# Performance work log

Measured on AMD Instinct MI355X. Metric: run time of the kernel, lower is better.

Reference implementation:

```python
import jax, jax.numpy as jnp
from jax import lax

D_MODEL = 1024
BATCH = 16
SEQ = 2048
DEPTH = 4
DEC_BATCH = 32
DEC_SEQ = 32
PAST_LEN = 4096

CHUNK = 64
Q_BLOCK = 128
GMLP_CHUNK = 128
D_A = D_MODEL // 4
N_A_HEADS = 4
A_HEAD = D_A // N_A_HEADS
D_B = D_MODEL // 2
N_B_HEADS = 8
V_DIM = D_B // N_B_HEADS
NOPE_DIM = 64
ROPE_DIM = 32
Q_LORA = 384
KV_LORA = 256
ROPE_THETA = 10000.0
ATTN_SCALE = (NOPE_DIM + ROPE_DIM) ** -0.5
D_C = D_MODEL // 4
N_C_BLOCKS = 4
C_HEAD = D_C // N_C_BLOCKS
LRU_CONV = 4
LRU_C = 8.0
D_MIX = D_A + D_B + D_C
IN_SPLITS = (D_A, D_A, Q_LORA, KV_LORA, ROPE_DIM, D_C, D_C)
D_IN = sum(IN_SPLITS)
D_FF = 2816
FFN_CONV = 3
ALPHA = (2.0 * DEPTH) ** 0.25
BETA = (8.0 * DEPTH) ** -0.25
LN_EPS = 1e-5
RMS_EPS = 1e-6


def _split_points(sizes):
    pts, acc = [], 0
    for s in sizes[:-1]:
        acc += s
        pts.append(acc)
    return pts


def layer_norm(x, g, b):
    xf = x.astype(jnp.float32)
    mu = jnp.mean(xf, axis=-1, keepdims=True)
    var = jnp.mean(jnp.square(xf - mu), axis=-1, keepdims=True)
    return ((xf - mu) * lax.rsqrt(var + LN_EPS) * g + b).astype(x.dtype)


def rms_norm(x, g):
    xf = x.astype(jnp.float32)
    ms = jnp.mean(jnp.square(xf), axis=-1, keepdims=True)
    return (xf * lax.rsqrt(ms + RMS_EPS) * g).astype(x.dtype)


def apply_rope(x, pos):
    r = x.shape[-1]
    inv = 1.0 / (ROPE_THETA ** (jnp.arange(0, r, 2, dtype=jnp.float32) / r))
    ang = pos.astype(jnp.float32)[:, None] * inv[None, :]
    cos = jnp.cos(ang)[None, :, None, :]
    sin = jnp.sin(ang)[None, :, None, :]
    xf = x.astype(jnp.float32)
    x1, x2 = xf[..., : r // 2], xf[..., r // 2:]
    return jnp.concatenate([x1 * cos - x2 * sin, x1 * sin + x2 * cos], axis=-1).astype(x.dtype)


def causal_dwconv(x, prev, w, b):
    k = w.shape[0]
    t = x.shape[1]
    xp = jnp.concatenate([prev.astype(x.dtype), x], axis=1)
    y = b + xp[:, 0:t] * w[0]
    for j in range(1, k):
        y = y + xp[:, j:j + t] * w[j]
    return y, xp[:, t:]


def gmlp_spatial_gate(u, v, w_s, b_s):
    bsz, t, _ = v.shape
    ln = min(t, GMLP_CHUNK)
    n = t // ln
    w = jnp.tril(w_s[:, :ln, :ln])
    vb = v.reshape(bsz, n, ln, N_A_HEADS, A_HEAD)
    s = jnp.einsum('hij,bnjhd->bnihd', w, vb) + b_s[:, :ln].T[None, None, :, :, None]
    return u * s.reshape(bsz, t, D_A)


def mla_prompt_attention(q_nope, q_rope, k_nope, k_rope, v):
    bsz, t, h, _ = q_nope.shape
    nb = t // Q_BLOCK
    kchunk = jnp.arange(t) // CHUNK
    neg = jnp.finfo(jnp.float32).min

    def block(args):
        qn, qr, qc = args
        s = (jnp.einsum('bqhd,bkhd->bhqk', qn, k_nope)
             + jnp.einsum('bqhr,bkr->bhqk', qr, k_rope)).astype(jnp.float32) * ATTN_SCALE
        s = jnp.where(kchunk[None, :] <= qc[:, None], s, neg)
        p = jax.nn.softmax(s, axis=-1).astype(v.dtype)
        return jnp.einsum('bhqk,bkhd->bqhd', p, v)

    qn_b = q_nope.reshape(bsz, nb, Q_BLOCK, h, NOPE_DIM).swapaxes(0, 1)
    qr_b = q_rope.reshape(bsz, nb, Q_BLOCK, h, ROPE_DIM).swapaxes(0, 1)
    qc_b = (jnp.arange(t) // CHUNK).reshape(nb, Q_BLOCK)
    out = lax.map(block, (qn_b, qr_b, qc_b))
    return out.swapaxes(0, 1).reshape(bsz, t, h, V_DIM)


def mla_sample_attention(q_nope, q_rope, c_all, kr_all, w_uk, w_uv):
    q_lat = jnp.einsum('bqhd,chd->bqhc', q_nope, w_uk)
    s = (jnp.einsum('bqhc,bkc->bhqk', q_lat, c_all)
         + jnp.einsum('bqhr,bkr->bhqk', q_rope, kr_all)).astype(jnp.float32) * ATTN_SCALE
    p = jax.nn.softmax(s, axis=-1).astype(c_all.dtype)
    o_lat = jnp.einsum('bhqk,bkc->bqhc', p, c_all)
    return jnp.einsum('bqhc,chd->bqhd', o_lat, w_uv)


def linear_recurrence(a, b, h0):
    def combine(left, right):
        a1, b1 = left
        a2, b2 = right
        return a1 * a2, a2 * b1 + b2
    a_cum, b_cum = lax.associative_scan(combine, (a, b), axis=1)
    h = a_cum * h0[:, None, :] + b_cum
    return h, h[:, -1]


def trunk_layer(x, pos, lp, lat_cache, kr_cache, lru_conv_prev, lru_h0, ffn_conv_prev):
    bsz, t, _ = x.shape
    z = x @ lp['w_in']
    u, v, cq, ckv, kr, xc_in, gate_c = jnp.split(z, _split_points(IN_SPLITS), axis=-1)

    u = jax.nn.gelu(u)
    v = jax.nn.gelu(v)
    a_out = gmlp_spatial_gate(u, v, lp['gmlp_w_s'], lp['gmlp_b_s'])

    cq_n = rms_norm(cq, lp['mla_q_norm_g'])
    q = (cq_n @ lp['mla_w_uq']).reshape(bsz, t, N_B_HEADS, NOPE_DIM + ROPE_DIM)
    q_nope = q[..., :NOPE_DIM]
    q_rope = apply_rope(q[..., NOPE_DIM:], pos)
    ckv_n = rms_norm(ckv, lp['mla_kv_norm_g'])
    kr_rot = apply_rope(kr[:, :, None, :], pos)[:, :, 0, :]
    if lat_cache is None:
        k_nope = jnp.einsum('btc,chd->bthd', ckv_n, lp['mla_w_uk'])
        v_b = jnp.einsum('btc,chd->bthd', ckv_n, lp['mla_w_uv'])
        b_out = mla_prompt_attention(q_nope, q_rope, k_nope, kr_rot, v_b)
    else:
        c_all = jnp.concatenate([lat_cache.astype(ckv_n.dtype), ckv_n], axis=1)
        kr_all = jnp.concatenate([kr_cache.astype(kr_rot.dtype), kr_rot], axis=1)
        b_out = mla_sample_attention(q_nope, q_rope, c_all, kr_all, lp['mla_w_uk'], lp['mla_w_uv'])

    xc, lru_conv_new = causal_dwconv(xc_in, lru_conv_prev, lp['lru_conv_w'], lp['lru_conv_b'])
    xb = xc.reshape(bsz, t, N_C_BLOCKS, C_HEAD)
    r = jax.nn.sigmoid(jnp.einsum('btnd,nde->btne', xb, lp['lru_w_r']).reshape(bsz, t, D_C) + lp['lru_b_r'])
    ig = jax.nn.sigmoid(jnp.einsum('btnd,nde->btne', xb, lp['lru_w_i']).reshape(bsz, t, D_C) + lp['lru_b_i'])
    log_a = -LRU_C * r.astype(jnp.float32) * jax.nn.softplus(-lp['lru_lam'].astype(jnp.float32))
    a = jnp.exp(log_a)
    b_in = jnp.sqrt(-jnp.expm1(2.0 * log_a)) * (ig * xc).astype(jnp.float32)
    h, h_last = linear_recurrence(a, b_in, lru_h0.astype(jnp.float32))
    c_out = h.astype(x.dtype) * jax.nn.gelu(gate_c)

    mix = jnp.concatenate([a_out, b_out.reshape(bsz, t, D_B), c_out], axis=-1) @ lp['w_o']
    x = layer_norm(ALPHA * x + mix, lp['ln1_g'], lp['ln1_b'])

    up = x @ lp['ffn_w_up']
    upc, ffn_conv_new = causal_dwconv(up, ffn_conv_prev, lp['ffn_conv_w'], lp['ffn_conv_b'])
    g_ff, val = upc[..., :D_FF], upc[..., D_FF:]
    f = (jax.nn.gelu(g_ff) * val) @ lp['ffn_w_down']
    x = layer_norm(ALPHA * x + f, lp['ln2_g'], lp['ln2_b'])
    return x, v, ckv_n, kr_rot, lru_conv_new, h_last.astype(x.dtype), ffn_conv_new


def setup_inputs(seed: int = 0) -> dict:
    key = jax.random.key(seed)
    ks = iter(jax.random.split(key, 40))
    f32 = jnp.float32

    def nrm(shape, scale):
        return jax.random.normal(next(ks), shape, f32) * scale

    u = jax.random.uniform(next(ks), (DEPTH, D_C), f32, minval=0.9, maxval=0.999)
    a_base = u ** (1.0 / LRU_C)
    lam = jnp.log(a_base) - jnp.log1p(-a_base)
    return {
        'x_prompt': nrm((BATCH, SEQ, D_MODEL), 1.0),
        'x_sample': nrm((DEC_BATCH, DEC_SEQ, D_MODEL), 1.0),
        'cache_kv_latent': nrm((DEPTH, DEC_BATCH, PAST_LEN, KV_LORA), 1.0),
        'cache_k_rope': nrm((DEPTH, DEC_BATCH, PAST_LEN, ROPE_DIM), 1.0),
        'state_lru_h': nrm((DEPTH, DEC_BATCH, D_C), 0.5),
        'state_lru_conv': nrm((DEPTH, DEC_BATCH, LRU_CONV - 1, D_C), 1.0),
        'state_ffn_conv': nrm((DEPTH, DEC_BATCH, FFN_CONV - 1, 2 * D_FF), 1.0),
        'ln1_g': 1.0 + nrm((DEPTH, D_MODEL), 0.02),
        'ln1_b': nrm((DEPTH, D_MODEL), 0.02),
        'ln2_g': 1.0 + nrm((DEPTH, D_MODEL), 0.02),
        'ln2_b': nrm((DEPTH, D_MODEL), 0.02),
        'w_in': nrm((DEPTH, D_MODEL, D_IN), D_MODEL ** -0.5),
        'w_o': nrm((DEPTH, D_MIX, D_MODEL), BETA * D_MIX ** -0.5),
        'gmlp_w_s': nrm((DEPTH, N_A_HEADS, GMLP_CHUNK, GMLP_CHUNK), GMLP_CHUNK ** -0.5),
        'gmlp_b_s': 1.0 + nrm((DEPTH, N_A_HEADS, GMLP_CHUNK), 0.02),
        'mla_q_norm_g': 1.0 + nrm((DEPTH, Q_LORA), 0.02),
        'mla_w_uq': nrm((DEPTH, Q_LORA, N_B_HEADS * (NOPE_DIM + ROPE_DIM)), Q_LORA ** -0.5),
        'mla_kv_norm_g': 1.0 + nrm((DEPTH, KV_LORA), 0.02),
        'mla_w_uk': nrm((DEPTH, KV_LORA, N_B_HEADS, NOPE_DIM), KV_LORA ** -0.5),
        'mla_w_uv': nrm((DEPTH, KV_LORA, N_B_HEADS, V_DIM), KV_LORA ** -0.5),
        'lru_conv_w': nrm((DEPTH, LRU_CONV, D_C), LRU_CONV ** -0.5),
        'lru_conv_b': nrm((DEPTH, D_C), 0.01),
        'lru_w_r': nrm((DEPTH, N_C_BLOCKS, C_HEAD, C_HEAD), C_HEAD ** -0.5),
        'lru_b_r': nrm((DEPTH, D_C), 0.01),
        'lru_w_i': nrm((DEPTH, N_C_BLOCKS, C_HEAD, C_HEAD), C_HEAD ** -0.5),
        'lru_b_i': nrm((DEPTH, D_C), 0.01),
        'lru_lam': lam,
        'ffn_w_up': nrm((DEPTH, D_MODEL, 2 * D_FF), D_MODEL ** -0.5),
        'ffn_conv_w': nrm((DEPTH, FFN_CONV, 2 * D_FF), FFN_CONV ** -0.5),
        'ffn_conv_b': nrm((DEPTH, 2 * D_FF), 0.01),
        'ffn_w_down': nrm((DEPTH, D_FF, D_MODEL), BETA * D_FF ** -0.5),
    }


def reference(x_prompt, x_sample, cache_kv_latent, cache_k_rope, state_lru_h, state_lru_conv,
              state_ffn_conv, ln1_g, ln1_b, ln2_g, ln2_b, w_in, w_o, gmlp_w_s, gmlp_b_s,
              mla_q_norm_g, mla_w_uq, mla_kv_norm_g, mla_w_uk, mla_w_uv, lru_conv_w, lru_conv_b,
              lru_w_r, lru_b_r, lru_w_i, lru_b_i, lru_lam, ffn_w_up, ffn_conv_w, ffn_conv_b,
              ffn_w_down):
    bp, s_len, _ = x_prompt.shape
    t_len = x_sample.shape[1]
    past = cache_kv_latent.shape[2]
    pos_p = jnp.arange(s_len)
    pos_d = past + jnp.arange(t_len)
    zeros_lru_conv = jnp.zeros((bp, LRU_CONV - 1, D_C), x_prompt.dtype)
    zeros_lru_h = jnp.zeros((bp, D_C), x_prompt.dtype)
    zeros_ffn_conv = jnp.zeros((bp, FFN_CONV - 1, 2 * D_FF), x_prompt.dtype)

    xp, xd = x_prompt, x_sample
    p_lat, p_kr, p_h, p_lconv, p_fconv = [], [], [], [], []
    s_lat, s_kr, s_v, s_h, s_lconv, s_fconv = [], [], [], [], [], []
    for l in range(DEPTH):
# ... rest of the reference not shown
```

## Files before the change

kernel.hip:

```cpp
#include <hip/hip_runtime.h>
#include <hip/hip_cooperative_groups.h>
#include <cstdio>
#include <cstdint>
namespace cg = cooperative_groups;

typedef _Float16 h16;
typedef _Float16 h8 __attribute__((ext_vector_type(8)));
typedef _Float16 h4 __attribute__((ext_vector_type(4)));
typedef _Float16 h2 __attribute__((ext_vector_type(2)));
typedef float f4 __attribute__((ext_vector_type(4)));
typedef short s4v __attribute__((__vector_size__(8)));
#define LAS __attribute__((address_space(3)))
#define DEVI __device__ __forceinline__

constexpr int DM = 1024, NB = 16, SEQ = 2048, DEPTH = 4, DBATCH = 32, DSEQ = 32, PAST = 4096;
constexpr int MP = NB * SEQ, MS = DBATCH * DSEQ, MT = MP + MS;
constexpr int DIN = 1696, ZW = 1792, DFF = 2816, DFF2 = 5632;
constexpr int QW = 768, KW = 768, VW = 512, QLW = 2304, CSW = 2560, KNW = 288;
constexpr float ALPHA = 1.681792830507429f;
constexpr float QSCALE = 0.14724444f;
constexpr int NPOS = SEQ + DSEQ;

constexpr size_t O_Y = 0;
constexpr size_t O_PLAT = (size_t)MT * DM;
// ... 265 lines not shown
            for (int r = 0; r < 8; ++r) xv[n][r] = *(const h4*)(xc + (size_t)ROW_OF(r) * 256 + ch); }
#pragma unroll
        for (int n = 0; n < 2; ++n) { const int ch = chb + n * 16;
#pragma unroll
            for (int r = 0; r < 8; ++r) { const int row = ROW_OF(r); f4 oa, ob;
#pragma unroll
                for (int e = 0; e < 4; ++e) { const float rg = sigmoid_f(acc[r >> 2][0][r & 3][n][e] + vbr[n][e]), ig = sigmoid_f(acc[r >> 2][1][r & 3][n][e] + vbi[n][e]);
                    const float la = rg * vsp[n][e]; oa[e] = __builtin_amdgcn_exp2f(1.4426950408889634f * la); ob[e] = __builtin_amdgcn_sqrtf(one_minus_exp(2.f * la)) * (ig * (float)xv[n][r][e]); }
                *(f4*)(a + (size_t)row * 256 + ch) = oa; *(f4*)(b + (size_t)row * 256 + ch) = ob; } }
    }
};
struct EpiQlat {
    static constexpr bool PERM = true;
    h16* qlat;
    DEVI void operator()(const Acc& acc, const Unit& u, int wr, int wc, int fr, int fq) const {
#pragma unroll
        EPI_ROWS { const int row = u.pm * BM + ai * HALF + wr * 64 + m * 16 + fr;
#pragma unroll
            for (int bj = 0; bj < 2; ++bj) { const int c = bj * HALF + wc * 32 + fq * 8;
                *(h8*)(qlat + (size_t)row * QLW + u.pn * 288 + c) = pack8(acc[ai][bj][m][0] * QSCALE, acc[ai][bj][m][1] * QSCALE); } }
    }
};
struct EpiRes {
    static constexpr bool PERM = false;
    h16* xh; const float* pst; const float* g; const float* b; bool ln; float* ost;
    DEVI void operator()(const Acc& acc, const Unit& u, int wr, int wc, int fr, int fq) const {
        const int rowb = u.pm * BM + wr * 64 + fr, colb = u.pn * BM + wc * 32 + fq * 4, lane = fq * 16 + fr;
        f4 gv[4], bv[4]; float mean[8], rstd[8];
#pragma unroll
        for (int k = 0; k < 4; ++k) { const int col = colb + (k >> 1) * HALF + (k & 1) * 16; gv[k] = ln ? *(const f4*)(g + col) : (f4){1.f, 1.f, 1.f, 1.f}; bv[k] = ln ? *(const f4*)(b + col) : (f4){0.f, 0.f, 0.f, 0.f}; }
#pragma unroll
        for (int r = 0; r < 8; ++r) { mean[r] = 0.f; rstd[r] = 1.f;
            if (ln) { const int row = ROW_OF(r); const float sm = pst[2 * row], sq = pst[2 * row + 1]; mean[r] = sm * (1.f / DM); rstd[r] = rsqrtf(sq * (1.f / DM) - mean[r] * mean[r] + 1e-5f); } }
        h4 cur[4], nxt[4];
#pragma unroll
        for (int k = 0; k < 4; ++k) cur[k] = *(const h4*)(xh + (size_t)ROW_OF(0) * DM + colb + (k >> 1) * HALF + (k & 1) * 16);
#pragma unroll
        for (int r = 0; r < 8; ++r) { const int row = ROW_OF(r);
            if (r < 7) {
#pragma unroll
                for (int k = 0; k < 4; ++k) nxt[k] = *(const h4*)(xh + (size_t)ROW_OF(r + 1) * DM + colb + (k >> 1) * HALF + (k & 1) * 16); }
            float s1 = 0.f, s2 = 0.f;
#pragma unroll
            for (int k = 0; k < 4; ++k) { const size_t o = (size_t)row * DM + colb + (k >> 1) * HALF + (k & 1) * 16;
                const f4 xv = (f4){(float)cur[k][0], (float)cur[k][1], (float)cur[k][2], (float)cur[k][3]};
                const f4 xr = (xv - mean[r]) * rstd[r] * gv[k] + bv[k];
                const f4 y = xr * ALPHA + acc[r >> 2][k >> 1][r & 3][k & 1];
                *(h4*)(xh + o) = pack4(y);
                s1 += (y[0] + y[1]) + (y[2] + y[3]); s2 += (y[0] * y[0] + y[1] * y[1]) + (y[2] * y[2] + y[3] * y[3]); }
            s1 += shx(s1, 16, lane); s2 += shx(s2, 16, lane); s1 += shx(s1, 32, lane); s2 += shx(s2, 32, lane);
            if (fq == 0) { atomicAdd(ost + 2 * row, s1); atomicAdd(ost + 2 * row + 1, s2); }
#pragma unroll
            for (int k = 0; k < 4; ++k) cur[k] = nxt[k]; }
    }
};
struct EpiUp {
    static constexpr bool PERM = true;
    h16* up; float* pfc; size_t sdelta; const float* st; const float* cv; const float* dv;
    DEVI void operator()(const Acc& acc, const Unit& u, int wr, int wc, int fr, int fq) const {
        const int rowb = u.pm * BM + wr * 64 + fr, colb = u.pn * BM + wc * 32 + fq * 8;
        float mean[8], rstd[8]; f4 c[2][2], d[2][2];
#pragma unroll
        for (int r = 0; r < 8; ++r) { const int row = ROW_OF(r); const float sm = st[2 * row], sq = st[2 * row + 1]; mean[r] = sm * (1.f / DM); rstd[r] = rsqrtf(sq * (1.f / DM) - mean[r] * mean[r] + 1e-5f); }
#pragma unroll
        for (int bj = 0; bj < 2; ++bj)
#pragma unroll
            for (int n = 0; n < 2; ++n) { c[bj][n] = *(const f4*)(cv + colb + bj * HALF + 4 * n); d[bj][n] = *(const f4*)(dv + colb + bj * HALF + 4 * n); }
#pragma unroll
        for (int r = 0; r < 8; ++r) { const int row = ROW_OF(r);
            bool has_st; size_t so;
            if (row < MP) { const int t = row & (SEQ - 1); has_st = t >= SEQ - 2; so = ((size_t)(row >> 11) * 2 + (t - (SEQ - 2))) * DFF2; }
            else { const int rs = row - MP, t = rs & 31; has_st = t >= DSEQ - 2; so = sdelta + ((size_t)(rs >> 5) * 2 + (t - (DSEQ - 2))) * DFF2; }
#pragma unroll
            for (int bj = 0; bj < 2; ++bj) { const int col = colb + bj * HALF;
                const f4 v0 = (acc[r >> 2][bj][r & 3][0] - c[bj][0] * mean[r]) * rstd[r] + d[bj][0], v1 = (acc[r >> 2][bj][r & 3][1] - c[bj][1] * mean[r]) * rstd[r] + d[bj][1];
                *(h8*)(up + (size_t)row * DFF2 + col) = pack8(v0, v1);
                if (has_st) { float* sp = pfc + so + col; *(f4*)sp = v0; *(f4*)(sp + 4) = v1; } } }
    }
};

template <int MODE>
DEVI void transpose_item(const float* W, int ldw, int nblk, h16* WT, int ldd, LAS float* scr, int item, int lane, const float* gs = nullptr, const float* bs = nullptr, float* csum = nullptr, float* dsum = nullptr) {
    const int kb = item / nblk, nb = item % nblk, k0 = 64 * kb, n0 = 32 * nb;
    int nsrc = n0 + (lane & 31);
    if (MODE == 1) { const int n = nsrc; if (n < 512) nsrc = (n >> 6) * 96 + (n & 63); else if (n < 640) nsrc = ((n - 512) >> 4) * 96 + 64 + ((n - 512) & 15); else nsrc = ((n - 640) >> 4) * 96 + 80 + ((n - 640) & 15); }
    float cs = 0.f, ds = 0.f;
#pragma unroll 8
    for (int i = 0; i < 32; ++i) { const int kk = 2 * i + (lane >> 5); float w = W[(size_t)(k0 + kk) * ldw + nsrc]; if (gs) { ds += bs[k0 + kk] * w; w *= gs[k0 + kk]; cs += w; } scr[kk * 33 + (lane & 31)] = w; }
    if (gs) { atomicAdd(csum + nsrc, cs); atomicAdd(dsum + nsrc, ds); }
    __builtin_amdgcn_fence(__ATOMIC_RELEASE, "wavefront"); asm volatile("s_waitcnt lgkmcnt(0)" ::: "memory");
    const int c = lane & 7;
#pragma unroll
    for (int j = 0; j < 4; ++j) { const int n = (lane >> 3) + 8 * j; const LAS float* s = scr + (8 * c) * 33 + n;
        h8 o; o[0] = (h16)s[0 * 33]; o[1] = (h16)s[1 * 33]; o[2] = (h16)s[2 * 33]; o[3] = (h16)s[3 * 33]; o[4] = (h16)s[4 * 33]; o[5] = (h16)s[5 * 33]; o[6] = (h16)s[6 * 33]; o[7] = (h16)s[7 * 33];
        *(h8*)(WT + (size_t)(n0 + n) * ldd + k0 + 8 * c) = o; }
    asm volatile("s_waitcnt lgkmcnt(0)" ::: "memory");
}

template <int NKS, int NCT, int NQS, int KSTR>
DEVI void attn_qk(LAS unsigned char* kbase, const h8 (&qf)[NQS][NKS], f4 (&o)[NQS][NCT], float (&mrow)[NQS], float (&lrow)[NQS], h8 (&pf)[NQS][2], const int nkt, const int lane) {
    const int fr = lane & 15, g = lane >> 4;
    f4 s[NQS][4];
#pragma unroll
    for (int qs = 0; qs < NQS; ++qs)
#pragma unroll
        for (int kt = 0; kt < 4; ++kt) s[qs][kt] = (f4){-1e30f, -1e30f, -1e30f, -1e30f};
#pragma unroll
    for (int kt = 0; kt < 4; ++kt) if (kt < nkt) {
#pragma unroll
        for (int qs = 0; qs < NQS; ++qs) s[qs][kt] = (f4){0.f, 0.f, 0.f, 0.f};
#pragma unroll
        for (int ks = 0; ks < NKS; ++ks) { const h8 kf = *(const LAS h8*)(kbase + (kt * 16 + fr) * KSTR + ks * 64 + g * 16);
// ... 21 lines not shown
        for (int k2 = 0; k2 < 2; ++k2) pf[qs][k2] = pack8(s[qs][2 * k2], s[qs][2 * k2 + 1]);
    }
    __builtin_amdgcn_sched_barrier(0);
}
template <int NCT, int NQS, int VSTR>
DEVI void attn_pv(LAS unsigned char* vbase, f4 (&o)[NQS][NCT], const h8 (&pf)[NQS][2], const int nkt, const int lane) {
    const int fr = lane & 15, g = lane >> 4, q_ = fr >> 2, p_ = fr & 3;
#pragma unroll
    for (int k2 = 0; k2 < 2; ++k2) if (2 * k2 < nkt) {
#pragma unroll
        for (int ct = 0; ct < NCT; ++ct) {
            const h4 lo = trrd(vbase + (32 * k2 + 4 * g + q_) * VSTR + (16 * ct + 4 * p_) * 2);
            const h4 hi = trrd(vbase + (32 * k2 + 16 + 4 * g + q_) * VSTR + (16 * ct + 4 * p_) * 2);
            const h8 vf = cat44(lo, hi);
#pragma unroll
            for (int qs = 0; qs < NQS; ++qs) o[qs][ct] = __builtin_amdgcn_mfma_f32_16x16x32_f16(vf, pf[qs][k2], o[qs][ct], 0, 0, 0); } }
    __builtin_amdgcn_sched_barrier(0);
}
template <int NKS, int NCT, int NQS, int KSTR, int VSTR>
DEVI void attn_tile(LAS unsigned char* kbase, LAS unsigned char* vbase, const h8 (&qf)[NQS][NKS], f4 (&o)[NQS][NCT], float (&mrow)[NQS], float (&lrow)[NQS], const int nkt, const int lane) {
    h8 pf[NQS][2];
    attn_qk<NKS, NCT, NQS, KSTR>(kbase, qf, o, mrow, lrow, pf, nkt, lane);
    attn_pv<NCT, NQS, VSTR>(vbase, o, pf, nkt, lane);
}


#define XB_TMO      128
#define XB_XCNT(j)  (256  + 64 * (j))
#define XB_XSUB(j)  (1280 + 64 * (j))
#define XB_XGEN(j)  (2304 + 64 * (j))
#define XB_TOP      3328
#define XB_TOPGEN   3392
#define XCD_BAR_WORDS 3456
#define XB_SPIN_CAP (1u << 18)
DEVI unsigned xb_ld(unsigned* p)              { return __hip_atomic_load(p, __ATOMIC_RELAXED, __HIP_MEMORY_SCOPE_AGENT); }
DEVI unsigned xb_add(unsigned* p, unsigned v) { return __hip_atomic_fetch_add(p, v, __ATOMIC_RELAXED, __HIP_MEMORY_SCOPE_AGENT); }
DEVI unsigned xb_xcc_id() { return (unsigned)__builtin_amdgcn_s_getreg((3 << 11) | 20) & 0xFu; }
#define XB_SPIN(cond, bar) do { unsigned _sp = 0; while (cond) { __builtin_amdgcn_s_sleep(1); \
    if ((++_sp & 255u) == 0u) { if (xb_ld(&(bar)[XB_TMO])) break; if (_sp > XB_SPIN_CAP) { atomicAdd(&(bar)[XB_TMO], 1u); break; } } } } while (0)
DEVI void xb_complete(unsigned* bar, unsigned x, unsigned& nloc, unsigned& nx, unsigned G) {
    unsigned sum, cnt, mine, sp = 0u;
    for (;;) {
        sum = 0u; cnt = 0u; mine = 0u;
#pragma unroll
        for (unsigned j = 0; j < 16; ++j) { const unsigned c = xb_ld(&bar[XB_XCNT(j)]); sum += c; cnt += (c > 0u) ? 1u : 0u; mine = (j == x) ? c : mine; }
        if (sum == G) break;
// ... 56 lines not shown
    const __attribute__((address_space(4))) Params* kp = (const __attribute__((address_space(4))) Params*)__builtin_amdgcn_kernarg_segment_ptr(); asm volatile("" : "+s"(kp)); \
    unsigned char* ws = kp->ws; float* out = kp->out; \
    (void)lane; (void)wave; (void)gw; (void)NGW; (void)gtid; (void)NGT; (void)out; (void)lq;
#define WSP(T, off) ((T*)(ws + (off)))
    for (int rep = 0; rep < NREP(0); ++rep) if (PHM & 1u) {
        int tid = wave_s * 64 + opaque_lane(); asm volatile("" : "+v"(tid));
        const int bid = blockIdx.x, G = gridDim.x, lane = tid & 63, wave = __builtin_amdgcn_readfirstlane(tid >> 6);
        const int gw = bid * 8 + wave, NGW = G * 8; const size_t gtid = (size_t)bid * 512 + tid, NGT = (size_t)G * 512;
        unsigned char* ws = p.ws;
        h16* xh = WSP(h16, W_XH); float* ropec = WSP(float, W_ROPE); float* ropes = ropec + NPOS * 16;
        for (size_t i = gtid; i < (size_t)MT * DM / 8; i += NGT) { const size_t e = i * 8; const float* src = e < (size_t)MP * DM ? p.in[0] + e : p.in[1] + (e - (size_t)MP * DM);
            *(h8*)(xh + e) = pack8(*(const f4*)src, *(const f4*)(src + 4)); }
        for (size_t i = gtid; i < (size_t)NPOS * 16; i += NGT) { const int pi = (int)(i >> 4), fi = (int)(i & 15); const double pos = pi < SEQ ? (double)pi : (double)(PAST + pi - SEQ);
            const double ang = pos * exp(-(double)fi / 16.0 * 9.210340371976184); ropec[i] = (float)cos(ang); ropes[i] = (float)sin(ang); }
        for (size_t i = gtid; i < (size_t)DEPTH * 256; i += NGT) WSP(float, W_SP)[i] = log1pf(expf(-p.in[26][i]));
        LAS float* scr = (LAS float*)(lds + wave * 8448);
        for (int l = 0; l < DEPTH; ++l) {
            h16* wt_in = WSP(h16, W_WIN + l * SZ_WIN); h16* wt_uq = WSP(h16, W_WUQ + l * SZ_WUQ); h16* wt_kv = WSP(h16, W_WKV + l * SZ_WKV);
            h16* wt_o = WSP(h16, W_WO + l * SZ_WO); h16* wt_os = WSP(h16, W_WOS + l * SZ_WOS); h16* wt_up = WSP(h16, W_WUP + l * SZ_WUP); h16* wt_dn = WSP(h16, W_WDN + l * SZ_WDN);
            h16* wt_ql = WSP(h16, W_WQL + l * SZ_WQL); h16* wt_g = WSP(h16, W_WG + l * SZ_WG);
            const float* w_in = p.in[11] + (size_t)l * DM * DIN; const float* w_o = p.in[12] + (size_t)l * DM * DM; const float* w_uq = p.in[16] + (size_t)l * 384 * 768;
            const float* w_uk = p.in[18] + (size_t)l * 256 * 512; const float* w_uv = p.in[19] + (size_t)l * 256 * 512; const float* w_up = p.in[27] + (size_t)l * DM * DFF2; const float* w_dn = p.in[30] + (size_t)l * DFF * DM;
            const float* w_r = p.in[22] + (size_t)l * 4 * 64 * 64; const float* w_i = p.in[24] + (size_t)l * 4 * 64 * 64;
            for (int it = gw; it < 16 * 53; it += NGW) transpose_item<0>(w_in, DIN, 53, wt_in, 1024, scr, it, lane, l > 0 ? p.in[9] + (l - 1) * DM : nullptr, l > 0 ? p.in[10] + (l - 1) * DM : nullptr, WSP(float, W_CD + l * SZ_CD), WSP(float, W_CD + l * SZ_CD) + ZW);
            for (int it = gw; it < 6 * 24; it += NGW) transpose_item<1>(w_uq, 768, 24, wt_uq, 384, scr, it, lane);
            for (int it = gw; it < 4 * 16; it += NGW) transpose_item<0>(w_uk, 512, 16, wt_kv, 256, scr, it, lane);
            for (int it = gw; it < 4 * 16; it += NGW) transpose_item<0>(w_uv, 512, 16, wt_kv + 512 * 256, 256, scr, it, lane);
            for (int it = gw; it < 16 * 32; it += NGW) transpose_item<0>(w_o, 1024, 32, wt_o, 1024, scr, it, lane);
            for (int it = gw; it < 16 * 176; it += NGW) transpose_item<0>(w_up, DFF2, 176, wt_up, 1024, scr, it, lane, p.in[7] + l * DM, p.in[8] + l * DM, WSP(float, W_CD + l * SZ_CD) + 2 * ZW, WSP(float, W_CD + l * SZ_CD) + 2 * ZW + DFF2);
            for (int it = gw; it < 44 * 32; it += NGW) transpose_item<0>(w_dn, 1024, 32, wt_dn, DFF, scr, it, lane);
            for (size_t i = gtid; i < (size_t)(ZW - DIN) * 1024 / 8; i += NGT) *(h8*)(wt_in + (size_t)DIN * 1024 + i * 8) = (h8){0, 0, 0, 0, 0, 0, 0, 0};
            for (size_t i = gtid; i < (size_t)512 * 256; i += NGT) { const int n = (int)(i >> 8), k = (int)(i & 255); const int pn = n >> 8, jj = n & 127, isI = (n >> 7) & 1, ch = pn * 128 + jj;
                float v = 0.f; if ((k >> 6) == (ch >> 6)) v = (isI ? w_i : w_r)[((ch >> 6) * 64 + (k & 63)) * 64 + (ch & 63)];
                wt_g[i] = (h16)v; }
            for (int it = gw; it < 8 * 24 * 16; it += NGW) { const int hh = it / (24 * 16), kt = (it / 16) % 24, ct = it % 16, fr = lane & 15, g4 = lane >> 4;
                f4 accq = (f4){0.f, 0.f, 0.f, 0.f};
#pragma unroll
                for (int ks = 0; ks < 2; ++ks) { const float* ap = w_uq + (size_t)(16 * kt + fr) * 768 + hh * 96 + 32 * ks + 8 * g4; const float* bp = w_uk + (size_t)(16 * ct + fr) * 512 + hh * 64 + 32 * ks + 8 * g4;
                    accq = __builtin_amdgcn_mfma_f32_16x16x32_f16(pack8(*(const f4*)ap, *(const f4*)(ap + 4)), pack8(*(const f4*)bp, *(const f4*)(bp + 4)), accq, 0, 0, 0); }
                *(h4*)(wt_ql + (size_t)(hh * 256 + 16 * ct + fr) * 384 + 16 * kt + 4 * g4) = pack4(accq); }
            for (size_t i = gtid; i < (size_t)8 * 64 * 256; i += NGT) { const int c = (int)(i & 255), hd = (int)(i >> 8); wt_os[i] = (h16)w_uv[(size_t)c * 512 + hd]; }
        }
    }
    grid.sync();

    for (int l = 0; l < DEPTH; ++l) {
        for (int rep = 0; rep < NREP(1); ++rep) if (PHM & (1u << 1)) { PH_BEGIN
          Gemm g{WSP(h16, W_XH), WSP(h16, W_WIN + lq * SZ_WIN), MT, ZW, 1024, 1024, 1024}; StaticOrder S; S.init(MT, ZW, G, bid); const int lp = lq > 0 ? lq - 1 : 0; EpiZ E{WSP(h16, W_Z), out + O_SV + (size_t)lq * MS * 256, WSP(float, W_STATS + (size_t)(lp * 2 + 1) * SZ_STATS), WSP(float, W_CD + lq * SZ_CD), WSP(float, W_CD + lq * SZ_CD) + ZW, lq > 0}; gemm_phase(lds, g, S, E, tid); }
        GSYNC();

        for (int rep = 0; rep < NREP(2); ++rep) if (PHM & (1u << 2)) { PH_BEGIN
            const float* qn_g = kp->in[15] + lq * 384; const float* kvn_g = kp->in[17] + lq * 256;
// ... 234 lines not shown
                    const float* abuf = WSP(float, W_A); const float* bbuf = WSP(float, W_B); const h16* z = WSP(h16, W_Z); h16* cats = WSP(h16, W_CATS);
                    const int it = item - N_SA - N_PA - N_PS, idx = it * 512 + tix, b = idx >> 8, ch = idx & 255;
                    float h = kp->in[4][((size_t)lq * DBATCH + b) * 256 + ch];
                    for (int t = 0; t < DSEQ; ++t) { const size_t r = (size_t)MP + b * 32 + t; h = abuf[r * 256 + ch] * h + bbuf[r * 256 + ch];
                        const float gt = (float)z[r * ZW + 1440 + ch]; cats[(size_t)(b * 32 + t) * 1024 + 768 + ch] = (h16)(h * gt); }
                    out[O_SH + ((size_t)lq * DBATCH + b) * 256 + ch] = h;
                }
            }
        }
        GSYNC();

        for (int rep = 0; rep < NREP(9); ++rep) if (PHM & (1u << 9)) { PH_BEGIN
          const int lp = lq > 0 ? lq - 1 : 0;
          Gemm g{WSP(h16, W_CAT), WSP(h16, W_WO + lq * SZ_WO), MT, 1024, 1024, 1024, 1024}; StaticOrder S; S.init(MT, 1024, G, bid);
          EpiRes E{WSP(h16, W_XH), WSP(float, W_STATS + (size_t)(lp * 2 + 1) * SZ_STATS), kp->in[9] + lp * DM, kp->in[10] + lp * DM, lq > 0, WSP(float, W_STATS + (size_t)(lq * 2) * SZ_STATS)}; gemm_phase(lds, g, S, E, tid); }
        GSYNC();

        for (int rep = 0; rep < NREP(12); ++rep) if (PHM & (1u << 12)) { PH_BEGIN
          Gemm g{WSP(h16, W_XH), WSP(h16, W_WUP + lq * SZ_WUP), MT, DFF2, 1024, 1024, 1024}; StaticOrder S; S.init(MT, DFF2, G, bid);
          EpiUp E{WSP(h16, W_UP), out + O_PFC + (size_t)lq * NB * 2 * DFF2, (O_SFC + (size_t)lq * DBATCH * 2 * DFF2) - (O_PFC + (size_t)lq * NB * 2 * DFF2), WSP(float, W_STATS + (size_t)(lq * 2) * SZ_STATS), WSP(float, W_CD + lq * SZ_CD) + 2 * ZW, WSP(float, W_CD + lq * SZ_CD) + 2 * ZW + DFF2}; gemm_phase(lds, g, S, E, tid); }
        GSYNC();

        for (int rep = 0; rep < NREP(13); ++rep) if (PHM & (1u << 13)) { PH_BEGIN
            const float* fw = kp->in[28] + (size_t)lq * 3 * DFF2; const float* fb = kp->in[29] + (size_t)lq * DFF2; const float* stf = kp->in[6] + (size_t)lq * DBATCH * 2 * DFF2;
            const h16* up = WSP(h16, W_UP); h16* act = WSP(h16, W_ACT);
            constexpr int RSEG = 32, NCG = DFF / 8;
            for (unsigned it = (unsigned)gtid; it < (unsigned)(NCG * (MT / RSEG)); it += (unsigned)NGT) { const int seg = (int)(it / (unsigned)NCG), cg = (int)(it - (unsigned)seg * NCG), j0 = cg * 8, row0 = seg * RSEG;
                const bool samp = row0 >= MP; const int t0 = samp ? 0 : (row0 & (SEQ - 1)), bb = (row0 - MP) >> 5;
                const f4 bg0 = *(const f4*)(fb + j0), bg1 = *(const f4*)(fb + j0 + 4), bv0 = *(const f4*)(fb + DFF + j0), bv1 = *(const f4*)(fb + DFF + j0 + 4);
                f4 wg0[3], wg1[3], wv0[3], wv1[3];
#pragma unroll
                for (int j = 0; j < 3; ++j) { const float* wj = fw + (size_t)j * DFF2; wg0[j] = *(const f4*)(wj + j0); wg1[j] = *(const f4*)(wj + j0 + 4); wv0[j] = *(const f4*)(wj + DFF + j0); wv1[j] = *(const f4*)(wj + DFF + j0 + 4); }
                f4 ag0, ag1, av0, av1, bg0_, bg1_, bv0_, bv1_;
                if (t0 > 0) { const h16* u2 = up + (size_t)(row0 - 2) * DFF2; const h16* u1 = u2 + DFF2;
                    const h8 a = *(const h8*)(u2 + j0), c = *(const h8*)(u2 + DFF + j0), d = *(const h8*)(u1 + j0), e = *(const h8*)(u1 + DFF + j0);
                    ag0 = (f4){(float)a[0], (float)a[1], (float)a[2], (float)a[3]}; ag1 = (f4){(float)a[4], (float)a[5], (float)a[6], (float)a[7]};
                    av0 = (f4){(float)c[0], (float)c[1], (float)c[2], (float)c[3]}; av1 = (f4){(float)c[4], (float)c[5], (float)c[6], (float)c[7]};
                    bg0_ = (f4){(float)d[0], (float)d[1], (float)d[2], (float)d[3]}; bg1_ = (f4){(float)d[4], (float)d[5], (float)d[6], (float)d[7]};
                    bv0_ = (f4){(float)e[0], (float)e[1], (float)e[2], (float)e[3]}; bv1_ = (f4){(float)e[4], (float)e[5], (float)e[6], (float)e[7]}; }
                else if (samp) { const float* s2 = stf + (size_t)bb * 2 * DFF2; const float* s1 = s2 + DFF2;
                    ag0 = *(const f4*)(s2 + j0); ag1 = *(const f4*)(s2 + j0 + 4); av0 = *(const f4*)(s2 + DFF + j0); av1 = *(const f4*)(s2 + DFF + j0 + 4);
                    bg0_ = *(const f4*)(s1 + j0); bg1_ = *(const f4*)(s1 + j0 + 4); bv0_ = *(const f4*)(s1 + DFF + j0); bv1_ = *(const f4*)(s1 + DFF + j0 + 4); }
                else { ag0 = ag1 = av0 = av1 = bg0_ = bg1_ = bv0_ = bv1_ = (f4){0.f, 0.f, 0.f, 0.f}; }
                const h16* ur = up + (size_t)row0 * DFF2 + j0; h16* ar = act + (size_t)row0 * DFF + j0;
#pragma unroll 4
                for (int r = 0; r < RSEG; ++r) { const h8 a = *(const h8*)(ur + (size_t)r * DFF2), c = *(const h8*)(ur + (size_t)r * DFF2 + DFF);
                    const f4 cg0 = (f4){(float)a[0], (float)a[1], (float)a[2], (float)a[3]}, cg1 = (f4){(float)a[4], (float)a[5], (float)a[6], (float)a[7]};
                    const f4 cv0 = (f4){(float)c[0], (float)c[1], (float)c[2], (float)c[3]}, cv1 = (f4){(float)c[4], (float)c[5], (float)c[6], (float)c[7]};
                    const f4 g0 = bg0 + ag0 * wg0[0] + bg0_ * wg0[1] + cg0 * wg0[2], g1 = bg1 + ag1 * wg1[0] + bg1_ * wg1[1] + cg1 * wg1[2];
                    const f4 v0 = bv0 + av0 * wv0[0] + bv0_ * wv0[1] + cv0 * wv0[2], v1 = bv1 + av1 * wv1[0] + bv1_ * wv1[1] + cv1 * wv1[2];
                    h8 o;
#pragma unroll
                    for (int e = 0; e < 4; ++e) { o[e] = (h16)(gelu_f(g0[e]) * v0[e]); o[4 + e] = (h16)(gelu_f(g1[e]) * v1[e]); }
                    *(h8*)(ar + (size_t)r * DFF) = o;
                    ag0 = bg0_; ag1 = bg1_; av0 = bv0_; av1 = bv1_; bg0_ = cg0; bg1_ = cg1; bv0_ = cv0; bv1_ = cv1; } }
        }
        GSYNC();

        for (int rep = 0; rep < NREP(14); ++rep) if (PHM & (1u << 14)) { PH_BEGIN
          Gemm g{WSP(h16, W_ACT), WSP(h16, W_WDN + lq * SZ_WDN), MT, 1024, DFF, DFF, DFF}; StaticOrder S; S.init(MT, 1024, G, bid); EpiRes E{WSP(h16, W_XH), WSP(float, W_STATS + (size_t)(lq * 2) * SZ_STATS), kp->in[7] + lq * DM, kp->in[8] + lq * DM, true, WSP(float, W_STATS + (size_t)(lq * 2 + 1) * SZ_STATS)}; gemm_phase(lds, g, S, E, tid); }
        GSYNC();

    }
    { const int l = DEPTH - 1; PH_BEGIN
        const float* gg = kp->in[9] + lq * DM; const float* bb = kp->in[10] + lq * DM; const h16* pre2 = WSP(h16, W_XH); const float* st = WSP(float, W_STATS + (size_t)(lq * 2 + 1) * SZ_STATS);
        for (size_t i = gtid; i < (size_t)MT * (DM / 4); i += NGT) { const int row = (int)(i >> 8), c = (int)(i & 255) * 4;
            const float sm = st[2 * row], sq = st[2 * row + 1], mean = sm * (1.f / DM), rstd = rsqrtf(sq * (1.f / DM) - mean * mean + 1e-5f);
            const h4 xv = *(const h4*)(pre2 + (size_t)row * DM + c);
            *(f4*)(out + O_Y + (size_t)row * DM + c) = ((f4){(float)xv[0], (float)xv[1], (float)xv[2], (float)xv[3]} - mean) * rstd * *(const f4*)(gg + c) + *(const f4*)(bb + c); }
    }
}

extern "C" void kernel_launch(void* const* d_in, const int* in_sizes, int n_in, void* d_out, int out_size, void* d_ws, size_t ws_size, hipStream_t stream) {
    constexpr size_t kDynLds = STAGE_BYTES;
    static int grid_blocks = 0;
    if (!grid_blocks) {
        if (n_in != 31 || (size_t)out_size != O_END || ws_size < W_END) { fprintf(stderr, "kernel_launch: unexpected shapes n_in %d out %d ws %zu (need %zu)\n", n_in, out_size, ws_size, (size_t)W_END); grid_blocks = -1; return; }
        int dev = 0, cus = 0, per_cu = 0;
        hipGetDevice(&dev);
        hipDeviceGetAttribute(&cus, hipDeviceAttributeMultiprocessorCount, dev);
        hipFuncSetAttribute((const void*)trunk_fwd, hipFuncAttributeMaxDynamicSharedMemorySize, (int)kDynLds);
        hipOccupancyMaxActiveBlocksPerMultiprocessor(&per_cu, (const void*)trunk_fwd, 512, kDynLds);
        if (per_cu < 1) per_cu = 1;
// ... 14 lines not shown
```

Before: 6.840 ms.

## Overlap sample-row down-projection with prompt conv-gate and vectorize residual epilogue

The FFN conv-gate phase is split. Sample rows are processed first in short 4-row segments. Then the first 16 blocks run the down-projection GEMM on the 1024 sample rows while the remaining blocks do the prompt conv-gate, and the final down-projection covers only the prompt rows. This moves the small GEMM off the critical path at the cost of an extra grid sync. The residual epilogue now uses a permuted column layout with 8-wide fp16 loads and stores, and the repeated weight-transpose pass skips its column-sum atomics on repetitions.

```diff
diff --git a/kernel.hip b/kernel.hip
--- a/kernel.hip
+++ b/kernel.hip
@@ -311,36 +311,37 @@
     }
 };
 struct EpiRes {
-    static constexpr bool PERM = false;
+    static constexpr bool PERM = true;
     h16* xh; const float* pst; const float* g; const float* b; bool ln; float* ost;
     DEVI void operator()(const Acc& acc, const Unit& u, int wr, int wc, int fr, int fq) const {
-        const int rowb = u.pm * BM + wr * 64 + fr, colb = u.pn * BM + wc * 32 + fq * 4, lane = fq * 16 + fr;
+        const int rowb = u.pm * BM + wr * 64 + fr, colb = u.pn * BM + wc * 32 + fq * 8, lane = fq * 16 + fr;
         f4 gv[4], bv[4]; float mean[8], rstd[8];
 #pragma unroll
-        for (int k = 0; k < 4; ++k) { const int col = colb + (k >> 1) * HALF + (k & 1) * 16; gv[k] = ln ? *(const f4*)(g + col) : (f4){1.f, 1.f, 1.f, 1.f}; bv[k] = ln ? *(const f4*)(b + col) : (f4){0.f, 0.f, 0.f, 0.f}; }
+        for (int k = 0; k < 4; ++k) { const int col = colb + (k >> 1) * HALF + (k & 1) * 4; gv[k] = ln ? *(const f4*)(g + col) : (f4){1.f, 1.f, 1.f, 1.f}; bv[k] = ln ? *(const f4*)(b + col) : (f4){0.f, 0.f, 0.f, 0.f}; }
 #pragma unroll
         for (int r = 0; r < 8; ++r) { mean[r] = 0.f; rstd[r] = 1.f;
             if (ln) { const int row = ROW_OF(r); const float sm = pst[2 * row], sq = pst[2 * row + 1]; mean[r] = sm * (1.f / DM); rstd[r] = rsqrtf(sq * (1.f / DM) - mean[r] * mean[r] + 1e-5f); } }
-        h4 cur[4], nxt[4];
-#pragma unroll
-        for (int k = 0; k < 4; ++k) cur[k] = *(const h4*)(xh + (size_t)ROW_OF(0) * DM + colb + (k >> 1) * HALF + (k & 1) * 16);
+        h8 cur[2], nxt[2];
+#pragma unroll
+        for (int bj = 0; bj < 2; ++bj) cur[bj] = *(const h8*)(xh + (size_t)ROW_OF(0) * DM + colb + bj * HALF);
 #pragma unroll
         for (int r = 0; r < 8; ++r) { const int row = ROW_OF(r);
             if (r < 7) {
 #pragma unroll
-                for (int k = 0; k < 4; ++k) nxt[k] = *(const h4*)(xh + (size_t)ROW_OF(r + 1) * DM + colb + (k >> 1) * HALF + (k & 1) * 16); }
+                for (int bj = 0; bj < 2; ++bj) nxt[bj] = *(const h8*)(xh + (size_t)ROW_OF(r + 1) * DM + colb + bj * HALF); }
             float s1 = 0.f, s2 = 0.f;
 #pragma unroll
-            for (int k = 0; k < 4; ++k) { const size_t o = (size_t)row * DM + colb + (k >> 1) * HALF + (k & 1) * 16;
-                const f4 xv = (f4){(float)cur[k][0], (float)cur[k][1], (float)cur[k][2], (float)cur[k][3]};
-                const f4 xr = (xv - mean[r]) * rstd[r] * gv[k] + bv[k];
-                const f4 y = xr * ALPHA + acc[r >> 2][k >> 1][r & 3][k & 1];
-                *(h4*)(xh + o) = pack4(y);
-                s1 += (y[0] + y[1]) + (y[2] + y[3]); s2 += (y[0] * y[0] + y[1] * y[1]) + (y[2] * y[2] + y[3] * y[3]); }
+            for (int bj = 0; bj < 2; ++bj) { f4 y[2];
+#pragma unroll
+                for (int n = 0; n < 2; ++n) { const int k = bj * 2 + n;
+                    const f4 xv = (f4){(float)cur[bj][4 * n], (float)cur[bj][4 * n + 1], (float)cur[bj][4 * n + 2], (float)cur[bj][4 * n + 3]};
+                    y[n] = ((xv - mean[r]) * rstd[r] * gv[k] + bv[k]) * ALPHA + acc[r >> 2][bj][r & 3][n];
+                    s1 += (y[n][0] + y[n][1]) + (y[n][2] + y[n][3]); s2 += (y[n][0] * y[n][0] + y[n][1] * y[n][1]) + (y[n][2] * y[n][2] + y[n][3] * y[n][3]); }
+                *(h8*)(xh + (size_t)row * DM + colb + bj * HALF) = pack8(y[0], y[1]); }
             s1 += shx(s1, 16, lane); s2 += shx(s2, 16, lane); s1 += shx(s1, 32, lane); s2 += shx(s2, 32, lane);
             if (fq == 0) { atomicAdd(ost + 2 * row, s1); atomicAdd(ost + 2 * row + 1, s2); }
 #pragma unroll
-            for (int k = 0; k < 4; ++k) cur[k] = nxt[k]; }
+            for (int bj = 0; bj < 2; ++bj) cur[bj] = nxt[bj]; }
     }
 };
 struct EpiUp {
@@ -376,7 +377,7 @@
     float cs = 0.f, ds = 0.f;
 #pragma unroll 8
     for (int i = 0; i < 32; ++i) { const int kk = 2 * i + (lane >> 5); float w = W[(size_t)(k0 + kk) * ldw + nsrc]; if (gs) { ds += bs[k0 + kk] * w; w *= gs[k0 + kk]; cs += w; } scr[kk * 33 + (lane & 31)] = w; }
-    if (gs) { atomicAdd(csum + nsrc, cs); atomicAdd(dsum + nsrc, ds); }
+    if (gs && csum) { atomicAdd(csum + nsrc, cs); atomicAdd(dsum + nsrc, ds); }
     __builtin_amdgcn_fence(__ATOMIC_RELEASE, "wavefront"); asm volatile("s_waitcnt lgkmcnt(0)" ::: "memory");
     const int c = lane & 7;
 #pragma unroll
@@ -444,6 +445,40 @@
     h8 pf[NQS][2];
     attn_qk<NKS, NCT, NQS, KSTR>(kbase, qf, o, mrow, lrow, pf, nkt, lane);
     attn_pv<NCT, NQS, VSTR>(vbase, o, pf, nkt, lane);
+}
+
+
+DEVI void conv_gate_items(unsigned it_begin, unsigned it_end, unsigned it_step, const int rseg, const h16* up, h16* act, const float* fw, const float* fb, const float* stf) {
+    constexpr int NCG = DFF / 8;
+    for (unsigned it = it_begin; it < it_end; it += it_step) { const int seg = (int)(it / (unsigned)NCG), cg = (int)(it - (unsigned)seg * NCG), j0 = cg * 8, row0 = seg * rseg;
+        const bool samp = row0 >= MP; const int t0 = samp ? ((row0 - MP) & 31) : (row0 & (SEQ - 1)), bb = (row0 - MP) >> 5;
+        const f4 bg0 = *(const f4*)(fb + j0), bg1 = *(const f4*)(fb + j0 + 4), bv0 = *(const f4*)(fb + DFF + j0), bv1 = *(const f4*)(fb + DFF + j0 + 4);
+        f4 wg0[3], wg1[3], wv0[3], wv1[3];
+#pragma unroll
+        for (int j = 0; j < 3; ++j) { const float* wj = fw + (size_t)j * DFF2; wg0[j] = *(const f4*)(wj + j0); wg1[j] = *(const f4*)(wj + j0 + 4); wv0[j] = *(const f4*)(wj + DFF + j0); wv1[j] = *(const f4*)(wj + DFF + j0 + 4); }
+        f4 ag0, ag1, av0, av1, bg0_, bg1_, bv0_, bv1_;
+        if (t0 > 0) { const h16* u2 = up + (size_t)(row0 - 2) * DFF2; const h16* u1 = u2 + DFF2;
+            const h8 a = *(const h8*)(u2 + j0), c = *(const h8*)(u2 + DFF + j0), d = *(const h8*)(u1 + j0), e = *(const h8*)(u1 + DFF + j0);
+            ag0 = (f4){(float)a[0], (float)a[1], (float)a[2], (float)a[3]}; ag1 = (f4){(float)a[4], (float)a[5], (float)a[6], (float)a[7]};
+            av0 = (f4){(float)c[0], (float)c[1], (float)c[2], (float)c[3]}; av1 = (f4){(float)c[4], (float)c[5], (float)c[6], (float)c[7]};
+            bg0_ = (f4){(float)d[0], (float)d[1], (float)d[2], (float)d[3]}; bg1_ = (f4){(float)d[4], (float)d[5], (float)d[6], (float)d[7]};
+            bv0_ = (f4){(float)e[0], (float)e[1], (float)e[2], (float)e[3]}; bv1_ = (f4){(float)e[4], (float)e[5], (float)e[6], (float)e[7]}; }
+        else if (samp) { const float* s2 = stf + (size_t)bb * 2 * DFF2; const float* s1 = s2 + DFF2;
+            ag0 = *(const f4*)(s2 + j0); ag1 = *(const f4*)(s2 + j0 + 4); av0 = *(const f4*)(s2 + DFF + j0); av1 = *(const f4*)(s2 + DFF + j0 + 4);
+            bg0_ = *(const f4*)(s1 + j0); bg1_ = *(const f4*)(s1 + j0 + 4); bv0_ = *(const f4*)(s1 + DFF + j0); bv1_ = *(const f4*)(s1 + DFF + j0 + 4); }
+        else { ag0 = ag1 = av0 = av1 = bg0_ = bg1_ = bv0_ = bv1_ = (f4){0.f, 0.f, 0.f, 0.f}; }
+        const h16* ur = up + (size_t)row0 * DFF2 + j0; h16* ar = act + (size_t)row0 * DFF + j0;
+#pragma unroll 4
+        for (int r = 0; r < rseg; ++r) { const h8 a = *(const h8*)(ur + (size_t)r * DFF2), c = *(const h8*)(ur + (size_t)r * DFF2 + DFF);
+            const f4 cg0 = (f4){(float)a[0], (float)a[1], (float)a[2], (float)a[3]}, cg1 = (f4){(float)a[4], (float)a[5], (float)a[6], (float)a[7]};
+            const f4 cv0 = (f4){(float)c[0], (float)c[1], (float)c[2], (float)c[3]}, cv1 = (f4){(float)c[4], (float)c[5], (float)c[6], (float)c[7]};
+            const f4 g0 = bg0 + ag0 * wg0[0] + bg0_ * wg0[1] + cg0 * wg0[2], g1 = bg1 + ag1 * wg1[0] + bg1_ * wg1[1] + cg1 * wg1[2];
+            const f4 v0 = bv0 + av0 * wv0[0] + bv0_ * wv0[1] + cv0 * wv0[2], v1 = bv1 + av1 * wv1[0] + bv1_ * wv1[1] + cv1 * wv1[2];
+            h8 o;
+#pragma unroll
+            for (int e = 0; e < 4; ++e) { o[e] = (h16)(gelu_f(g0[e]) * v0[e]); o[4 + e] = (h16)(gelu_f(g1[e]) * v1[e]); }
+            *(h8*)(ar + (size_t)r * DFF) = o;
+            ag0 = bg0_; ag1 = bg1_; av0 = bv0_; av1 = bv1_; bg0_ = cg0; bg1_ = cg1; bv0_ = cv0; bv1_ = cv1; } }
 }
 
 
@@ -546,12 +581,12 @@
             const float* w_in = p.in[11] + (size_t)l * DM * DIN; const float* w_o = p.in[12] + (size_t)l * DM * DM; const float* w_uq = p.in[16] + (size_t)l * 384 * 768;
             const float* w_uk = p.in[18] + (size_t)l * 256 * 512; const float* w_uv = p.in[19] + (size_t)l * 256 * 512; const float* w_up = p.in[27] + (size_t)l * DM * DFF2; const float* w_dn = p.in[30] + (size_t)l * DFF * DM;
             const float* w_r = p.in[22] + (size_t)l * 4 * 64 * 64; const float* w_i = p.in[24] + (size_t)l * 4 * 64 * 64;
-            for (int it = gw; it < 16 * 53; it += NGW) transpose_item<0>(w_in, DIN, 53, wt_in, 1024, scr, it, lane, l > 0 ? p.in[9] + (l - 1) * DM : nullptr, l > 0 ? p.in[10] + (l - 1) * DM : nullptr, WSP(float, W_CD + l * SZ_CD), WSP(float, W_CD + l * SZ_CD) + ZW);
+            for (int it = gw; it < 16 * 53; it += NGW) transpose_item<0>(w_in, DIN, 53, wt_in, 1024, scr, it, lane, l > 0 ? p.in[9] + (l - 1) * DM : nullptr, l > 0 ? p.in[10] + (l - 1) * DM : nullptr, rep ? nullptr : WSP(float, W_CD + l * SZ_CD), WSP(float, W_CD + l * SZ_CD) + ZW);
             for (int it = gw; it < 6 * 24; it += NGW) transpose_item<1>(w_uq, 768, 24, wt_uq, 384, scr, it, lane);
             for (int it = gw; it < 4 * 16; it += NGW) transpose_item<0>(w_uk, 512, 16, wt_kv, 256, scr, it, lane);
             for (int it = gw; it < 4 * 16; it += NGW) transpose_item<0>(w_uv, 512, 16, wt_kv + 512 * 256, 256, scr, it, lane);
             for (int it = gw; it < 16 * 32; it += NGW) transpose_item<0>(w_o, 1024, 32, wt_o, 1024, scr, it, lane);
-            for (int it = gw; it < 16 * 176; it += NGW) transpose_item<0>(w_up, DFF2, 176, wt_up, 1024, scr, it, lane, p.in[7] + l * DM, p.in[8] + l * DM, WSP(float, W_CD + l * SZ_CD) + 2 * ZW, WSP(float, W_CD + l * SZ_CD) + 2 * ZW + DFF2);
+            for (int it = gw; it < 16 * 176; it += NGW) transpose_item<0>(w_up, DFF2, 176, wt_up, 1024, scr, it, lane, p.in[7] + l * DM, p.in[8] + l * DM, rep ? nullptr : WSP(float, W_CD + l * SZ_CD) + 2 * ZW, WSP(float, W_CD + l * SZ_CD) + 2 * ZW + DFF2);
             for (int it = gw; it < 44 * 32; it += NGW) transpose_item<0>(w_dn, 1024, 32, wt_dn, DFF, scr, it, lane);
             for (size_t i = gtid; i < (size_t)(ZW - DIN) * 1024 / 8; i += NGT) *(h8*)(wt_in + (size_t)DIN * 1024 + i * 8) = (h8){0, 0, 0, 0, 0, 0, 0, 0};
             for (size_t i = gtid; i < (size_t)512 * 256; i += NGT) { const int n = (int)(i >> 8), k = (int)(i & 255); const int pn = n >> 8, jj = n & 127, isI = (n >> 7) & 1, ch = pn * 128 + jj;
@@ -832,43 +867,19 @@
         GSYNC();
 
         for (int rep = 0; rep < NREP(13); ++rep) if (PHM & (1u << 13)) { PH_BEGIN
-            const float* fw = kp->in[28] + (size_t)lq * 3 * DFF2; const float* fb = kp->in[29] + (size_t)lq * DFF2; const float* stf = kp->in[6] + (size_t)lq * DBATCH * 2 * DFF2;
-            const h16* up = WSP(h16, W_UP); h16* act = WSP(h16, W_ACT);
-            constexpr int RSEG = 32, NCG = DFF / 8;
-            for (unsigned it = (unsigned)gtid; it < (unsigned)(NCG * (MT / RSEG)); it += (unsigned)NGT) { const int seg = (int)(it / (unsigned)NCG), cg = (int)(it - (unsigned)seg * NCG), j0 = cg * 8, row0 = seg * RSEG;
-                const bool samp = row0 >= MP; const int t0 = samp ? 0 : (row0 & (SEQ - 1)), bb = (row0 - MP) >> 5;
-                const f4 bg0 = *(const f4*)(fb + j0), bg1 = *(const f4*)(fb + j0 + 4), bv0 = *(const f4*)(fb + DFF + j0), bv1 = *(const f4*)(fb + DFF + j0 + 4);
-                f4 wg0[3], wg1[3], wv0[3], wv1[3];
-#pragma unroll
-                for (int j = 0; j < 3; ++j) { const float* wj = fw + (size_t)j * DFF2; wg0[j] = *(const f4*)(wj + j0); wg1[j] = *(const f4*)(wj + j0 + 4); wv0[j] = *(const f4*)(wj + DFF + j0); wv1[j] = *(const f4*)(wj + DFF + j0 + 4); }
-                f4 ag0, ag1, av0, av1, bg0_, bg1_, bv0_, bv1_;
-                if (t0 > 0) { const h16* u2 = up + (size_t)(row0 - 2) * DFF2; const h16* u1 = u2 + DFF2;
-                    const h8 a = *(const h8*)(u2 + j0), c = *(const h8*)(u2 + DFF + j0), d = *(const h8*)(u1 + j0), e = *(const h8*)(u1 + DFF + j0);
-                    ag0 = (f4){(float)a[0], (float)a[1], (float)a[2], (float)a[3]}; ag1 = (f4){(float)a[4], (float)a[5], (float)a[6], (float)a[7]};
-                    av0 = (f4){(float)c[0], (float)c[1], (float)c[2], (float)c[3]}; av1 = (f4){(float)c[4], (float)c[5], (float)c[6], (float)c[7]};
-                    bg0_ = (f4){(float)d[0], (float)d[1], (float)d[2], (float)d[3]}; bg1_ = (f4){(float)d[4], (float)d[5], (float)d[6], (float)d[7]};
-                    bv0_ = (f4){(float)e[0], (float)e[1], (float)e[2], (float)e[3]}; bv1_ = (f4){(float)e[4], (float)e[5], (float)e[6], (float)e[7]}; }
-                else if (samp) { const float* s2 = stf + (size_t)bb * 2 * DFF2; const float* s1 = s2 + DFF2;
-                    ag0 = *(const f4*)(s2 + j0); ag1 = *(const f4*)(s2 + j0 + 4); av0 = *(const f4*)(s2 + DFF + j0); av1 = *(const f4*)(s2 + DFF + j0 + 4);
-                    bg0_ = *(const f4*)(s1 + j0); bg1_ = *(const f4*)(s1 + j0 + 4); bv0_ = *(const f4*)(s1 + DFF + j0); bv1_ = *(const f4*)(s1 + DFF + j0 + 4); }
-                else { ag0 = ag1 = av0 = av1 = bg0_ = bg1_ = bv0_ = bv1_ = (f4){0.f, 0.f, 0.f, 0.f}; }
-                const h16* ur = up + (size_t)row0 * DFF2 + j0; h16* ar = act + (size_t)row0 * DFF + j0;
-#pragma unroll 4
-                for (int r = 0; r < RSEG; ++r) { const h8 a = *(const h8*)(ur + (size_t)r * DFF2), c = *(const h8*)(ur + (size_t)r * DFF2 + DFF);
-                    const f4 cg0 = (f4){(float)a[0], (float)a[1], (float)a[2], (float)a[3]}, cg1 = (f4){(float)a[4], (float)a[5], (float)a[6], (float)a[7]};
-                    const f4 cv0 = (f4){(float)c[0], (float)c[1], (float)c[2], (float)c[3]}, cv1 = (f4){(float)c[4], (float)c[5], (float)c[6], (float)c[7]};
-                    const f4 g0 = bg0 + ag0 * wg0[0] + bg0_ * wg0[1] + cg0 * wg0[2], g1 = bg1 + ag1 * wg1[0] + bg1_ * wg1[1] + cg1 * wg1[2];
-                    const f4 v0 = bv0 + av0 * wv0[0] + bv0_ * wv0[1] + cv0 * wv0[2], v1 = bv1 + av1 * wv1[0] + bv1_ * wv1[1] + cv1 * wv1[2];
-                    h8 o;
-#pragma unroll
-                    for (int e = 0; e < 4; ++e) { o[e] = (h16)(gelu_f(g0[e]) * v0[e]); o[4 + e] = (h16)(gelu_f(g1[e]) * v1[e]); }
-                    *(h8*)(ar + (size_t)r * DFF) = o;
-                    ag0 = bg0_; ag1 = bg1_; av0 = bv0_; av1 = bv1_; bg0_ = cg0; bg1_ = cg1; bv0_ = cv0; bv1_ = cv1; } }
-        }
+            conv_gate_items((unsigned)((MP / 4) * (DFF / 8)) + (unsigned)gtid, (unsigned)((MT / 4) * (DFF / 8)), (unsigned)NGT, 4, WSP(h16, W_UP), WSP(h16, W_ACT),
+                            kp->in[28] + (size_t)lq * 3 * DFF2, kp->in[29] + (size_t)lq * DFF2, kp->in[6] + (size_t)lq * DBATCH * 2 * DFF2); }
         GSYNC();
+        for (int rep = 0; rep < NREP(13); ++rep) if (PHM & (1u << 13)) { PH_BEGIN
+            if (bid < 16) { const size_t ro = (size_t)(MP / BM + (bid >> 2)) * BM;
+                Gemm g{WSP(h16, W_ACT) + ro * DFF, WSP(h16, W_WDN + lq * SZ_WDN), BM, 1024, DFF, DFF, DFF}; StaticOrder S; S.init(BM, 1024, 4, bid & 3);
+                EpiRes E{WSP(h16, W_XH) + ro * DM, WSP(float, W_STATS + (size_t)(lq * 2) * SZ_STATS) + 2 * ro, kp->in[7] + lq * DM, kp->in[8] + lq * DM, true, WSP(float, W_STATS + (size_t)(lq * 2 + 1) * SZ_STATS) + 2 * ro}; gemm_phase(lds, g, S, E, tid); }
+            else conv_gate_items((unsigned)(gtid - 16 * 512), (unsigned)((DFF / 8) * (MP / 32)), (unsigned)(NGT - 16 * 512), 32, WSP(h16, W_UP), WSP(h16, W_ACT),
+                                 kp->in[28] + (size_t)lq * 3 * DFF2, kp->in[29] + (size_t)lq * DFF2, kp->in[6] + (size_t)lq * DBATCH * 2 * DFF2); }
+        GSYNC();
 
         for (int rep = 0; rep < NREP(14); ++rep) if (PHM & (1u << 14)) { PH_BEGIN
-          Gemm g{WSP(h16, W_ACT), WSP(h16, W_WDN + lq * SZ_WDN), MT, 1024, DFF, DFF, DFF}; StaticOrder S; S.init(MT, 1024, G, bid); EpiRes E{WSP(h16, W_XH), WSP(float, W_STATS + (size_t)(lq * 2) * SZ_STATS), kp->in[7] + lq * DM, kp->in[8] + lq * DM, true, WSP(float, W_STATS + (size_t)(lq * 2 + 1) * SZ_STATS)}; gemm_phase(lds, g, S, E, tid); }
+          Gemm g{WSP(h16, W_ACT), WSP(h16, W_WDN + lq * SZ_WDN), MP, 1024, DFF, DFF, DFF}; StaticOrder S; S.init(MP, 1024, G, bid); EpiRes E{WSP(h16, W_XH), WSP(float, W_STATS + (size_t)(lq * 2) * SZ_STATS), kp->in[7] + lq * DM, kp->in[8] + lq * DM, true, WSP(float, W_STATS + (size_t)(lq * 2 + 1) * SZ_STATS)}; gemm_phase(lds, g, S, E, tid); }
         GSYNC();
 
     }
```

Measured after the change: 6.596 ms. -3.6%, faster.
